# Optimization experiments

Hardware: AMD Instinct MI355X
Metric: run time of the kernel (lower is better)

Reference implementation:

```python
import jax, jax.numpy as jnp
from jax import lax
import numpy as np

D_MODEL = 1024
BATCH = 16
SEQ = 2048
DEPTH = 4
DEC_BATCH = 4
DEC_SEQ = 4096

GRID_W = 64
BRANCH_W = 256
N_BRANCH = 4
HEAD_DIM = 64
ATTN_SCALE = HEAD_DIM ** -0.5
NA_HEADS = BRANCH_W // HEAD_DIM
NA_KH = 8
NA_KW = 16
NA_QB = 16
NA_KSPAN = 32
HG_HEADS = 4
HG_DK = BRANCH_W // HG_HEADS
HG_CHUNK = 64
SG_GROUPS = 4
SG_CHUNK = 128
DIL_HEADS = BRANCH_W // HEAD_DIM
DIL_CONFIGS = ((128, 1), (512, 4), (2048, 16))
D_FF = -(-8 * D_MODEL // (3 * 256)) * 256
IN_SIZES = (3 * BRANCH_W,
            BRANCH_W, BRANCH_W, BRANCH_W, BRANCH_W, BRANCH_W,
            2 * BRANCH_W,
            3 * BRANCH_W)
IN_WIDTH = sum(IN_SIZES)
NEG = -1e30
EPS = 1e-6


def _rms_norm(x, g):
    xf = x.astype(jnp.float32)
    y = xf * lax.rsqrt(jnp.mean(xf * xf, axis=-1, keepdims=True) + EPS)
    return (y * g.astype(jnp.float32)).astype(x.dtype)


def _heads(t, n):
    return t.reshape(t.shape[0], t.shape[1], n, -1)


def _alibi_slopes(n):
    start = 2.0 ** (-8.0 / n)
    return np.array([start ** (h + 1) for h in range(n)], np.float32)


def _neighbourhood_attention(q, k, v, rpb):
    B, L, H, hd = q.shape
    rows = L // GRID_W
    kh = min(NA_KH, rows)
    ncb = GRID_W // NA_QB
    r = np.arange(rows)
    row_idx = np.clip(r - kh // 2, 0, rows - kh)[:, None] + np.arange(kh)[None, :]
    qcol = np.arange(GRID_W).reshape(ncb, NA_QB)
    col0 = np.clip(np.arange(ncb) * NA_QB - NA_KW // 2, 0, GRID_W - NA_KSPAN)
    col_idx = col0[:, None] + np.arange(NA_KSPAN)[None, :]
    win0 = np.clip(qcol - NA_KW // 2, 0, GRID_W - NA_KW)
    kc = col_idx[:, None, :]
    col_valid = (kc >= win0[..., None]) & (kc < win0[..., None] + NA_KW)
    row_off = row_idx - r[:, None] + NA_KH - 1
    col_off = np.clip(kc - qcol[..., None], -(NA_KW - 1), NA_KW - 1) + NA_KW - 1
    bias = rpb[:, row_off[:, None, None, :, None], col_off[None, :, :, None, :]]
    bias = jnp.where(col_valid[None, None, :, :, None, :], bias.astype(jnp.float32), NEG)
    qg = q.reshape(B, rows, ncb, NA_QB, H, hd)
    kg = k.reshape(B, rows, GRID_W, H, hd)[:, row_idx][:, :, :, col_idx]
    vg = v.reshape(B, rows, GRID_W, H, hd)[:, row_idx][:, :, :, col_idx]
    s = jnp.einsum('brnqhd,brknjhd->bhrnqkj', qg, kg, preferred_element_type=jnp.float32) * ATTN_SCALE + bias[None]
    p = jax.nn.softmax(s.reshape(B, H, rows, ncb, NA_QB, kh * NA_KSPAN), axis=-1).reshape(s.shape)
    o = jnp.einsum('bhrnqkj,brknjhd->brnqhd', p.astype(v.dtype), vg)
    return o.reshape(B, L, H, hd)


def _hgrn2_scan(q, k, logf, v):
    B, L, H, dk = q.shape
    dv = v.shape[-1]
    C = HG_CHUNK
    nc = L // C

    def chunks(t):
        return t.reshape(B, nc, C, H, t.shape[-1]).transpose(1, 0, 3, 2, 4)

    qc, kc, gc, vc = chunks(q), chunks(k), chunks(logf), chunks(v)
    A = jnp.cumsum(gc, axis=3)
    lower = np.tril(np.ones((C, C), bool))[:, :, None]

    def step(S, inp):
        qi, ki, ai, vi = inp
        diff = ai[:, :, :, None, :] - ai[:, :, None, :, :]
        decay = jnp.where(lower, jnp.exp(jnp.where(lower, diff, 0.0)), 0.0)
        att = jnp.einsum('bhti,bhtsi,bhsi->bhts', qi, decay, ki)
        o = jnp.einsum('bhts,bhsj->bhtj', att, vi) + jnp.einsum('bhti,bhij->bhtj', qi * jnp.exp(ai), S)
        a_last = ai[:, :, -1, :]
        k_dec = ki * jnp.exp(a_last[:, :, None, :] - ai)
        S = S * jnp.exp(a_last)[..., None] + jnp.einsum('bhsi,bhsj->bhij', k_dec, vi)
        return S, o

    S0 = jnp.zeros((B, H, dk, dv), jnp.float32)
    _, o = lax.scan(step, S0, (qc, kc, A, vc))
    return o.transpose(1, 0, 3, 2, 4).reshape(B, L, H, dv)


def _hgrn2_bidirectional(f_fwd, f_bwd, q_pre, i_pre, g_pre, lb, gnorm):
    B, L, _ = q_pre.shape
    f32 = jnp.float32
    q = jax.nn.silu(_heads(q_pre, HG_HEADS).astype(f32))
    v = _heads(i_pre, HG_HEADS).astype(f32)

    def gates(f_pre, lbd):
        x = _heads(f_pre, HG_HEADS).astype(f32)
        lbd = lbd.reshape(HG_HEADS, HG_DK)
        f = lbd + (1.0 - lbd) * jax.nn.sigmoid(x)
        kk = (1.0 - lbd) * jax.nn.sigmoid(-x)
        return kk, jnp.log(f)

    k_f, lf_f = gates(f_fwd, lb[0])
    k_b, lf_b = gates(f_bwd, lb[1])
    flip = lambda t: jnp.flip(t, axis=1)
    o = _hgrn2_scan(q, k_f, lf_f, v) + flip(_hgrn2_scan(flip(q), flip(k_b), flip(lf_b), flip(v)))
    o = o * lax.rsqrt(jnp.mean(o * o, axis=-1, keepdims=True) + EPS)
    return o.reshape(B, L, BRANCH_W) * gnorm.astype(f32) * jax.nn.silu(g_pre.astype(f32))


def _spatial_gating(uv, ln_g, ln_b, w_s, b_s):
    B, L, _ = uv.shape
    z = jax.nn.gelu(uv.astype(jnp.float32))
    u, v = jnp.split(z, 2, axis=-1)
    mu = jnp.mean(v, axis=-1, keepdims=True)
    var = jnp.mean(jnp.square(v - mu), axis=-1, keepdims=True)
    v = (v - mu) * lax.rsqrt(var + EPS) * ln_g.astype(jnp.float32) + ln_b.astype(jnp.float32)
    v = v.reshape(B, L // SG_CHUNK, SG_CHUNK, SG_GROUPS, BRANCH_W // SG_GROUPS)
    mixed = jnp.einsum('gts,bnsgc->bntgc', w_s.astype(jnp.float32), v) + b_s.astype(jnp.float32).T[:, :, None]
    return u * mixed.reshape(B, L, BRANCH_W)


def _dilated_group(q, k, v, half, dil, slopes):
    B, L, H, hd = q.shape
    n = L // dil
    blk = half // dil
    nb = -(-n // blk)
    n_pad = nb * blk

    def to_classes(t):
        return t.reshape(B, n, dil, H, hd).transpose(0, 2, 3, 1, 4)

    pad_q = ((0, 0), (0, 0), (0, 0), (0, n_pad - n), (0, 0))
    pad_k = ((0, 0), (0, 0), (0, 0), (blk, n_pad - n + blk), (0, 0))
    qc = jnp.pad(to_classes(q), pad_q).reshape(B, dil, H, nb, blk, hd)

    def key_windows(t):
        tb = jnp.pad(to_classes(t), pad_k).reshape(B, dil, H, nb + 2, blk, hd)
        return jnp.concatenate([tb[:, :, :, :-2], tb[:, :, :, 1:-1], tb[:, :, :, 2:]], axis=4)

    kw, vw = key_windows(k), key_windows(v)
    qi = np.arange(n_pad).reshape(nb, blk)
    ki = (np.arange(nb)[:, None] - 1) * blk + np.arange(3 * blk)[None, :]
    step = ki[:, None, :] - qi[:, :, None]
    valid = (np.abs(step) <= blk) & (ki[:, None, :] >= 0) & (ki[:, None, :] < n)
    dist = (np.abs(step) * dil).astype(np.float32)
    bias = jnp.where(valid[None], -slopes[:, None, None, None] * dist[None], NEG)
    s = jnp.einsum('bchnqd,bchnkd->bchnqk', qc, kw, preferred_element_type=jnp.float32) * ATTN_SCALE + bias[None, None]
    m = jnp.max(s, axis=-1)
    e = jnp.exp(s - m[..., None])
    den = jnp.sum(e, axis=-1)
    o = jnp.einsum('bchnqk,bchnkd->bchnqd', e, vw.astype(jnp.float32)) / den[..., None]

    def from_classes(t):
        t = t.reshape(B, dil, H, n_pad, *t.shape[5:])[:, :, :, :n]
        t = jnp.moveaxis(t, 3, 1)
        return t.reshape(B, L, H, *t.shape[4:])

    return from_classes(o), from_classes(m), from_classes(den)


def _dilated_attention(q, k, v):
    slopes = jnp.asarray(_alibi_slopes(DIL_HEADS))
    outs, maxes, dens = [], [], []
    for window, dil in DIL_CONFIGS:
        o, m, d = _dilated_group(q, k, v, window // 2, dil, slopes)
        outs.append(o); maxes.append(m); dens.append(d)
    ms = jnp.stack(maxes)
    wts = jnp.stack(dens) * jnp.exp(ms - jnp.max(ms, axis=0))
    wts = wts / jnp.sum(wts, axis=0)
    return jnp.einsum('gblh,gblhd->blhd', wts, jnp.stack(outs))


def _token_mixer(h, w_in, w_gate, b_gate, w_branch, w_o, na_rpb, lb, hg_gnorm, sg_ln_g, sg_ln_b, sg_w, sg_b):
    B, L, _ = h.shape
    proj = h @ w_in
    cuts = [int(i) for i in np.cumsum(IN_SIZES)[:-1]]
    na_qkv, hg_ff, hg_fb, hg_q, hg_i, hg_g, sg_uv, dl_qkv = jnp.split(proj, cuts, axis=-1)
    nq, nk, nv = jnp.split(na_qkv, 3, axis=-1)
    y_na = _neighbourhood_attention(_heads(nq, NA_HEADS), _heads(nk, NA_HEADS), _heads(nv, NA_HEADS), na_rpb)
    y_hg = _hgrn2_bidirectional(hg_ff, hg_fb, hg_q, hg_i, hg_g, lb, hg_gnorm)
    y_sg = _spatial_gating(sg_uv, sg_ln_g, sg_ln_b, sg_w, sg_b)
    dq, dk, dv = jnp.split(dl_qkv, 3, axis=-1)
    y_dl = _dilated_attention(_heads(dq, DIL_HEADS), _heads(dk, DIL_HEADS), _heads(dv, DIL_HEADS))
    branches = (y_na.reshape(B, L, BRANCH_W), y_hg, y_sg, y_dl.reshape(B, L, BRANCH_W))
    merged = jnp.zeros_like(h)
    for bi in range(N_BRANCH):
        gate = jax.nn.sigmoid(h @ w_gate[bi] + b_gate[bi])
        merged = merged + gate * (branches[bi].astype(h.dtype) @ w_branch[bi])
    return merged @ w_o


def _swiglu(h, wg, wu, wd):
    return (jax.nn.silu(h @ wg) * (h @ wu)) @ wd


def _trunk(x, c, w_ada, b_ada, g_norm_mix, g_norm_ffn, w_in, w_gate, b_gate, w_branch, w_o,
           na_rpb, hg_lb, hg_gnorm, sg_ln_g, sg_ln_b, sg_w, sg_b, w_ffn_gate, w_ffn_up, w_ffn_down, g_final):
    lb_soft = jax.nn.softmax(hg_lb.astype(jnp.float32), axis=1)
    lower_bounds = jnp.cumsum(lb_soft, axis=1) - lb_soft[:, :1]
    cs = jax.nn.silu(c)
    for l in range(DEPTH):
        mod = cs @ w_ada[l] + b_ada[l]
        sh1, sc1, g1, sh2, sc2, g2 = [m[:, None, :] for m in jnp.split(mod, 6, axis=-1)]
        h = _rms_norm(x, g_norm_mix[l]) * (1 + sc1) + sh1
        y = _token_mixer(h, w_in[l], w_gate[l], b_gate[l], w_branch[l], w_o[l], na_rpb[l], lower_bounds[:, l],
                         hg_gnorm[l], sg_ln_g[l], sg_ln_b[l], sg_w[l], sg_b[l])
        x = x + (g1 * y).astype(x.dtype)
        h = _rms_norm(x, g_norm_ffn[l]) * (1 + sc2) + sh2
        x = x + (g2 * _swiglu(h, w_ffn_gate[l], w_ffn_up[l], w_ffn_down[l])).astype(x.dtype)
    return _rms_norm(x, g_final)


def setup_inputs(seed: int = 0) -> dict:
    key = jax.random.key(seed)
    ks = jax.random.split(key, 32)
    nrm = lambda i, shape, s: jax.random.normal(ks[i], shape, jnp.float32) * s
    D = D_MODEL
    return {
        "x_prompt": nrm(0, (BATCH, SEQ, D), 1.0),
        "x_sample": nrm(1, (DEC_BATCH, DEC_SEQ, D), 1.0),
        "c_prompt": nrm(2, (BATCH, D), 1.0),
        "c_sample": nrm(3, (DEC_BATCH, D), 1.0),
        "w_ada": nrm(4, (DEPTH, D, 6 * D), 0.5 * D ** -0.5),
        "b_ada": nrm(5, (DEPTH, 6 * D), 0.01),
        "g_norm_mix": 1.0 + nrm(6, (DEPTH, D), 0.1),
        "g_norm_ffn": 1.0 + nrm(7, (DEPTH, D), 0.1),
        "w_in": nrm(8, (DEPTH, D, IN_WIDTH), D ** -0.5),
        "w_gate": nrm(9, (DEPTH, N_BRANCH, D, D), D ** -0.5),
        "b_gate": nrm(10, (DEPTH, N_BRANCH, D), 0.01),
        "w_branch": nrm(11, (DEPTH, N_BRANCH, BRANCH_W, D), BRANCH_W ** -0.5),
# ... rest of the reference not shown
```

## Files before the change

kernel.hip:

```cpp
#include <hip/hip_runtime.h>
#include <hip/hip_cooperative_groups.h>
#include <cstdio>
#include <cstdint>
namespace cg = cooperative_groups;

#define LAS __attribute__((address_space(3)))
typedef unsigned short bf16_t;
typedef short bf16x8 __attribute__((ext_vector_type(8)));
typedef float f32x4 __attribute__((ext_vector_type(4)));
typedef unsigned u32x4 __attribute__((ext_vector_type(4)));
typedef unsigned u32x2 __attribute__((ext_vector_type(2)));

constexpr int DM = 1024, TC = 16384, NCHUNK = 3, NIN = 3328, DFF = 2816, NLAYER = 4, NB = 20;
constexpr int P_NAQ = 0, P_NAK = 256, P_NAV = 512, P_FF = 768, P_FB = 1024, P_HQ = 1280, P_HI = 1536, P_HGATE = 1792, P_SU = 2048, P_SV = 2304, P_DQ = 2560, P_DK = 2816, P_DV = 3072;
constexpr float EPSV = 1e-6f;
constexpr int LDS_BYTES = 163840;
constexpr int NTHR = 512;

constexpr size_t OFF_CTL = 0;
constexpr size_t OFF_MOD = 16384;
constexpr size_t SZ_MOD = (size_t)NB * NLAYER * 6144 * 4;
constexpr size_t OFF_MODP = OFF_MOD + SZ_MOD;
constexpr size_t OFF_WIN = OFF_MODP + 8 * SZ_MOD;
constexpr size_t OFF_WG = OFF_WIN + (size_t)NLAYER * NIN * DM * 2;
constexpr size_t OFF_WB = OFF_WG + (size_t)NLAYER * 4 * DM * DM * 2;
constexpr size_t OFF_WO = OFF_WB + (size_t)NLAYER * DM * DM * 2;
constexpr size_t OFF_WGU = OFF_WO + (size_t)NLAYER * DM * DM * 2;
constexpr size_t OFF_WD = OFF_WGU + (size_t)NLAYER * 2 * DFF * DM * 2;
constexpr size_t OFF_SGW = OFF_WD + (size_t)NLAYER * DM * DFF * 2;
constexpr size_t OFF_H = OFF_SGW + (size_t)NLAYER * 4 * 128 * 128 * 2;
constexpr size_t OFF_P = OFF_H + (size_t)TC * DM * 2;
constexpr size_t OFF_BR = OFF_P + (size_t)TC * NIN * 2;
constexpr size_t OFF_MG = OFF_BR + (size_t)TC * DM * 2;
constexpr size_t OFF_HGST = OFF_MG + (size_t)TC * DM * 2;
constexpr size_t OFF_HGD = OFF_HGST + (size_t)256 * 8 * 4096 * 4;
constexpr size_t WS_END = OFF_HGD + (size_t)256 * 8 * 64 * 4;
constexpr size_t MERGE_SCR_PER_BLOCK = 131072 + 262144;

struct Params {
    const float* in[24];
    float* out;
    unsigned char* ws;
};

__device__ __forceinline__ unsigned pk2(float lo, float hi) { unsigned r; asm("v_cvt_pk_bf16_f32 %0, %1, %2" : "=v"(r) : "v"(lo), "v"(hi)); return r; }
__device__ __forceinline__ bf16_t f2bf(float f) { return (bf16_t)(pk2(f, 0.f) & 0xffffu); }
__device__ __forceinline__ float bf2f(unsigned b) { return __uint_as_float(b << 16); }
__device__ __forceinline__ float bflo(unsigned w) { return __uint_as_float(w << 16); }
__device__ __forceinline__ float bfhi(unsigned w) { return __uint_as_float(w & 0xffff0000u); }
__device__ __forceinline__ float sigmoidf_(float x) { return 1.f / (1.f + __expf(-x)); }
__device__ __forceinline__ float siluf_(float x) { return x * sigmoidf_(x); }
__device__ __forceinline__ float gelu_tanh(float x) { return x * sigmoidf_(1.5957691216f * (x + 0.044715f * x * x * x)); }
__device__ __forceinline__ float wave_sum(float v) {
#pragma unroll
    for (int o = 1; o < 64; o <<= 1) v += __shfl_xor(v, o);
    return v;
}
__device__ __forceinline__ int opaque_tid() { int t = threadIdx.x; asm volatile("" : "+v"(t)); return t; }
#define MFMA16(a, b, c) __builtin_amdgcn_mfma_f32_16x16x32_bf16((a), (b), (c), 0, 0, 0)

__device__ __forceinline__ int chunk_L(int ck) { return ck < 2 ? 2048 : 4096; }
__device__ __forceinline__ int chunk_bbase(int ck) { return ck * 8; }

namespace pg8 {
constexpr int BM = 256, BK = 64, HALF = 128, HTB = HALF * BK * 2, STAGE_BYTES = 8 * HTB, NXCD = 8, WGM = 8;
__host__ __device__ __forceinline__ int lds_byte(int r, int c) { const int st = (r >> 4) * 2 + (c >> 5), rr = r & 15, cc = c & 31, ob = rr * 64 + cc * 2; return st * 1024 + (ob ^ (((ob >> 9) & 1) << 5)); }
__host__ __device__ __forceinline__ void stage_rc(int b, int& R, int& C) { const int st = b / 1024, sb = b % 1024, swz = sb ^ (((sb >> 9) & 1) << 5); R = (st >> 1) * 16 + swz / 64; C = (st & 1) * 32 + (swz % 64) / 2; }
__host__ __device__ __forceinline__ int perm32(int rho) { const int n = rho >> 4, i = rho & 15; return 8 * (i >> 2) + 4 * n + (i & 3); }

struct Unit { const char* a; const char* b; int nt; int pm, pn, kind; };

struct TileOrder {
    int nM, nN, nwg, G, c;
    __device__ __forceinline__ void init(int nM_, int nN_, int G_, int c_) { nM = nM_; nN = nN_; nwg = nM * nN; G = G_; c = c_; }
    __device__ __forceinline__ bool tile(int i, int& pm, int& pn) const {
        const long L = (long)i * G + c; if (L >= nwg) return false;
        int wgid = (int)L; { const int q = nwg / NXCD, r = nwg % NXCD, xcd = wgid % NXCD, off = wgid / NXCD; wgid = (xcd < r ? xcd * (q + 1) : r * (q + 1) + (xcd - r) * q) + off; }
        const int nig = WGM * nN, gid = wgid / nig, fm = gid * WGM, gsz = (nM - fm) < WGM ? (nM - fm) : WGM;
        pm = fm + ((wgid % nig) % gsz); pn = (wgid % nig) / gsz; return true;
    }
};

template <class Epi, class Sched>
__device__ __forceinline__ void gemm_phase(LAS unsigned char* lds, const int lda, const int ldb, const Sched& S, const Epi& E) {
    const int tid = opaque_tid(), wid = __builtin_amdgcn_readfirstlane(tid >> 6), lane = tid & 63, wr = wid >> 2, wc = wid & 3, fr = lane & 15, fq = lane >> 4;
    unsigned voffA[2], voffB[2];
#pragma unroll
    for (int i = 0; i < 2; ++i) { int R, C; stage_rc(tid * 16 + i * 8192, R, C); const int Rb = Epi::PERM ? ((R & ~31) + perm32(R & 31)) : R;
        voffA[i] = (unsigned)(R * lda + C) * 2u; voffB[i] = (unsigned)(Rb * ldb + C) * 2u; }
    const size_t kstep = (size_t)(BK * 2);
    const size_t hstepA = (size_t)HALF * lda * 2, hstepB = (size_t)HALF * ldb * 2;
    const unsigned ldsw = (unsigned)wid * 1024u;
    const int aoff = lds_byte(wr * 64 + fr, fq * 8), boff = lds_byte(wc * 32 + fr, fq * 8);
#define PG8_SA(b, h) (((b) * 2 + (h)) * HTB)
#define PG8_SB(b, h) ((4 + (b) * 2 + (h)) * HTB)
#define PG8_STAGE(bufoff, gbase, voff) do { _Pragma("unroll") for (int _i = 0; _i < 2; ++_i) \
        __builtin_amdgcn_global_load_lds((const unsigned*)((const char*)(gbase) + (voff)[_i]), (LAS unsigned*)(lds + (bufoff) + ldsw + _i * 8192), 16, 0, 0); } while (0)
#define PG8_LDA(dst, b, h) do { _Pragma("unroll") for (int m = 0; m < 4; ++m) _Pragma("unroll") for (int k = 0; k < 2; ++k) dst[m][k] = *(const LAS bf16x8*)(lds + PG8_SA(b, h) + aoff + m * 2048 + k * 1024); } while (0)
#define PG8_LDB(dst, b, h) do { _Pragma("unroll") for (int n = 0; n < 2; ++n) _Pragma("unroll") for (int k = 0; k < 2; ++k) dst[n][k] = *(const LAS bf16x8*)(lds + PG8_SB(b, h) + boff + n * 2048 + k * 1024); } while (0)
#define PG8_MMA(ai, bj, At, Bt) do { __builtin_amdgcn_s_setprio(1); _Pragma("unroll") for (int m = 0; m < 4; ++m) _Pragma("unroll") for (int n = 0; n < 2; ++n) _Pragma("unroll") for (int k = 0; k < 2; ++k) \
        acc[ai][bj][m][n] = __builtin_amdgcn_mfma_f32_16x16x32_bf16(Bt[n][k], At[m][k], acc[ai][bj][m][n], 0, 0, 0); __builtin_amdgcn_s_setprio(0); } while (0)
#define PG8_WAIT_V(n) asm volatile("s_waitcnt vmcnt(" #n ")" ::: "memory")
#define PG8_WAIT_L(n) asm volatile("s_waitcnt lgkmcnt(" #n ")" ::: "memory")
#define PG8_BAR __builtin_amdgcn_s_barrier()
#define PG8_SCHED __builtin_amdgcn_sched_barrier(0)
    Unit cur, nxt; int ui = 0;
    if (!S.next(0, cur)) return;
    f32x4 acc[2][2][4][2];
#pragma unroll
    for (int a = 0; a < 2; ++a)
#pragma unroll
        for (int b = 0; b < 2; ++b)
#pragma unroll
            for (int m = 0; m < 4; ++m)
#pragma unroll
                for (int n = 0; n < 2; ++n) acc[a][b][m][n] = (f32x4){0.f, 0.f, 0.f, 0.f};
    bf16x8 At[4][2], B0[2][2], B1[2][2];
    const char* cA = cur.a; const char* cB = cur.b;
    PG8_STAGE(PG8_SB(0, 0), cB, voffB); PG8_STAGE(PG8_SA(0, 0), cA, voffA); PG8_STAGE(PG8_SB(0, 1), cB + hstepB, voffB); PG8_STAGE(PG8_SA(0, 1), cA + hstepA, voffA);
    if (wr == 1) PG8_BAR;
// ... 47 lines not shown
#undef PG8_LDA
#undef PG8_LDB
#undef PG8_MMA
#undef PG8_WAIT_V
#undef PG8_WAIT_L
#undef PG8_BAR
#undef PG8_SCHED
}
}
using pg8::Unit;

struct SchedStd {
    pg8::TileOrder to; const char* A; const char* B; size_t atile, btile; int nt; int skip_pn;
    __device__ __forceinline__ bool next(int i, Unit& u) const {
        int pm, pn; if (!to.tile(i, pm, pn)) return false;
        pn += (pn >= skip_pn) ? 1 : 0;
        u.pm = pm; u.pn = pn; u.kind = 0; u.nt = nt; u.a = A + (size_t)pm * atile; u.b = B + (size_t)pn * btile; return true;
    }
};
struct SchedOne {
    const char* A; const char* B; int nt, pm, pn;
    __device__ __forceinline__ bool next(int i, Unit& u) const { if (i > 0) return false; u.pm = pm; u.pn = pn; u.kind = 0; u.nt = nt; u.a = A; u.b = B; return true; }
};
struct SchedMerge {
    pg8::TileOrder to; const char* H; const char* BR; const char* WG; const char* WB;
    __device__ __forceinline__ bool next(int i, Unit& u) const {
        int pm, pn; if (!to.tile(i >> 3, pm, pn)) return false;
        const int sub = i & 7, bi = sub >> 1;
        u.pm = pm; u.pn = pn; u.kind = sub;
        if (sub & 1) { u.nt = 16; u.a = H + (size_t)pm * (256 * DM * 2); u.b = WG + (size_t)bi * (DM * DM * 2) + (size_t)pn * (256 * DM * 2); }
        else { u.nt = 4; u.a = BR + (size_t)pm * (256 * DM * 2) + bi * 512; u.b = WB + (size_t)pn * (256 * DM * 2) + bi * 512; }
        return true;
    }
};

struct EpiProj {
    static constexpr bool PERM = true;
    bf16_t* O; int ldc;
    __device__ __forceinline__ void operator()(const f32x4 (&acc)[2][2][4][2], const Unit& u, int wr, int wc, int fr, int fq) const {
        const int row0 = u.pm * 256 + wr * 64 + fr, col0 = u.pn * 256 + wc * 32 + 8 * fq;
#pragma unroll
        for (int ai = 0; ai < 2; ++ai)
#pragma unroll
            for (int m = 0; m < 4; ++m) { bf16_t* rowp = O + (size_t)(row0 + ai * 128 + m * 16) * ldc + col0;
#pragma unroll
                for (int bj = 0; bj < 2; ++bj) { const f32x4 v0 = acc[ai][bj][m][0], v1 = acc[ai][bj][m][1];
                    u32x4 o; o.x = pk2(v0[0], v0[1]); o.y = pk2(v0[2], v0[3]); o.z = pk2(v1[0], v1[1]); o.w = pk2(v1[2], v1[3]);
                    *(u32x4*)(rowp + bj * 128) = o; } }
    }
};
struct EpiAct {
    static constexpr bool PERM = true;
    bf16_t* O;
    __device__ __forceinline__ void operator()(const f32x4 (&acc)[2][2][4][2], const Unit& u, int wr, int wc, int fr, int fq) const {
        const int row0 = u.pm * 256 + wr * 64 + fr, col0 = u.pn * 128 + wc * 32 + 8 * fq;
#pragma unroll
        for (int ai = 0; ai < 2; ++ai)
#pragma unroll
            for (int m = 0; m < 4; ++m) { bf16_t* rowp = O + (size_t)(row0 + ai * 128 + m * 16) * DFF + col0;
                float r[8];
#pragma unroll
                for (int n = 0; n < 2; ++n)
#pragma unroll
                    for (int j = 0; j < 4; ++j) { const float g = acc[ai][0][m][n][j], up = acc[ai][1][m][n][j]; r[n * 4 + j] = siluf_(g) * up; }
                u32x4 o; o.x = pk2(r[0], r[1]); o.y = pk2(r[2], r[3]); o.z = pk2(r[4], r[5]); o.w = pk2(r[6], r[7]);
                *(u32x4*)rowp = o; }
    }
};
struct EpiRes {
    static constexpr bool PERM = false;
    float* X; const float* gm; int L; int bbase;
    __device__ __forceinline__ void operator()(const f32x4 (&acc)[2][2][4][2], const Unit& u, int wr, int wc, int fr, int fq) const {
        const int row0 = u.pm * 256 + wr * 64 + fr, col0 = u.pn * 256 + wc * 32 + 4 * fq;
        const int b = bbase + (u.pm * 256) / L;
        const float* g = gm + (size_t)b * (NLAYER * 6144) + col0;
        f32x4 gv[2][2];
#pragma unroll
        for (int bj = 0; bj < 2; ++bj)
#pragma unroll
            for (int n = 0; n < 2; ++n) gv[bj][n] = *(const f32x4*)(g + bj * 128 + n * 16);
#pragma unroll
        for (int ai = 0; ai < 2; ++ai)
#pragma unroll
            for (int m = 0; m < 4; ++m) { float* rowp = X + (size_t)(row0 + ai * 128 + m * 16) * DM + col0;
#pragma unroll
                for (int bj = 0; bj < 2; ++bj)
#pragma unroll
                    for (int n = 0; n < 2; ++n) { f32x4* p = (f32x4*)(rowp + bj * 128 + n * 16); const f32x4 x = *p; *p = x + gv[bj][n] * acc[ai][bj][m][n]; } }
    }
};
struct EpiMerge {
    static constexpr bool PERM = true;
    bf16_t* MG; const float* bgate;
    unsigned char* scr;
    __device__ __forceinline__ void operator()(const f32x4 (&acc)[2][2][4][2], const Unit& u, int wr, int wc, int fr, int fq) const {
        const int tid = opaque_tid(), bi = u.kind >> 1;
        unsigned char* pbp = scr + tid * 16;
        unsigned char* pmp = scr + 131072 + tid * 16;
        if ((u.kind & 1) == 0) {
#pragma unroll
            for (int bj = 0; bj < 2; ++bj)
#pragma unroll
                for (int ai = 0; ai < 2; ++ai)
#pragma unroll
                    for (int m = 0; m < 4; ++m) { const f32x4 v0 = acc[ai][bj][m][0], v1 = acc[ai][bj][m][1];
                        u32x4 o; o.x = pk2(v0[0], v0[1]); o.y = pk2(v0[2], v0[3]); o.z = pk2(v1[0], v1[1]); o.w = pk2(v1[2], v1[3]);
                        *(u32x4*)pbp = o; pbp += 8192; asm volatile("" : "+v"(pbp)); }
        } else {
            const int row0 = u.pm * 256 + wr * 64 + fr, col0 = u.pn * 256 + wc * 32 + 8 * fq;
            const float* bg = bgate + bi * DM + col0;
            bf16_t* mgp = MG + (size_t)row0 * DM + col0;
#pragma unroll
            for (int bj = 0; bj < 2; ++bj) {
                const f32x4 b0 = *(const f32x4*)(bg + bj * 128), b1 = *(const f32x4*)(bg + bj * 128 + 4);
#pragma unroll
                for (int ai = 0; ai < 2; ++ai)
#pragma unroll
                    for (int m = 0; m < 4; ++m) {
                        const u32x4 pv = *(const u32x4*)pbp; pbp += 8192; asm volatile("" : "+v"(pbp));
                        const f32x4 a0 = acc[ai][bj][m][0] + b0, a1 = acc[ai][bj][m][1] + b1;
                        f32x4 r0, r1;
                        r0[0] = sigmoidf_(a0[0]) * bflo(pv.x); r0[1] = sigmoidf_(a0[1]) * bfhi(pv.x); r0[2] = sigmoidf_(a0[2]) * bflo(pv.y); r0[3] = sigmoidf_(a0[3]) * bfhi(pv.y);
                        r1[0] = sigmoidf_(a1[0]) * bflo(pv.z); r1[1] = sigmoidf_(a1[1]) * bfhi(pv.z); r1[2] = sigmoidf_(a1[2]) * bflo(pv.w); r1[3] = sigmoidf_(a1[3]) * bfhi(pv.w);
                        if (bi > 0) { r0 += *(const f32x4*)pmp; r1 += *(const f32x4*)(pmp + 8192); }
                        if (bi < 3) { *(f32x4*)pmp = r0; *(f32x4*)(pmp + 8192) = r1; }
                        else { u32x4 o; o.x = pk2(r0[0], r0[1]); o.y = pk2(r0[2], r0[3]); o.z = pk2(r1[0], r1[1]); o.w = pk2(r1[2], r1[3]);
                            bf16_t* q = mgp + (size_t)(ai * 128 + m * 16) * DM + bj * 128; asm volatile("" : "+v"(q));
                            *(u32x4*)q = o; }
                        pmp += 16384; asm volatile("" : "+v"(pmp)); }
            }
        }
    }
};

__device__ __forceinline__ void transpose_item(const float* W, int N, int k0, int n0, bf16_t* dst  , int ldwt, LAS float* scr, int lane) {
#pragma unroll 8
    for (int i = 0; i < 32; ++i) { const int kk = 2 * i + (lane >> 5); scr[kk * 33 + (lane & 31)] = W[(size_t)(k0 + kk) * N + n0 + (lane & 31)]; }
    __builtin_amdgcn_wave_barrier();
    const int c = lane & 7;
#pragma unroll
    for (int j = 0; j < 4; ++j) { const int n = (lane >> 3) + 8 * j; const LAS float* s = scr + (8 * c) * 33 + n;
        u32x4 o; o.x = pk2(s[0 * 33], s[1 * 33]); o.y = pk2(s[2 * 33], s[3 * 33]); o.z = pk2(s[4 * 33], s[5 * 33]); o.w = pk2(s[6 * 33], s[7 * 33]);
        *(u32x4*)(dst + (size_t)n * ldwt + 8 * c) = o; }
    __builtin_amdgcn_wave_barrier();
}

__device__ __forceinline__ void phase_prologue(const Params& p, LAS unsigned char* lds) {
    const int tid = opaque_tid(), lane = tid & 63, wave = tid >> 6;
    unsigned char* ws = p.ws;
    {
        LAS float* scr = (LAS float*)(lds + wave * 8704);
        const int gw = blockIdx.x * 8 + wave, NGW = gridDim.x * 8;
        constexpr int I_IN = 16 * (NIN / 32), I_G = 4 * 16 * 32, I_B = 4 * 4 * 32, I_O = 16 * 32, I_F = 16 * (DFF / 32), I_D = (DFF / 64) * 32;
        constexpr int PER_LAYER = I_IN + I_G + I_B + I_O + 2 * I_F + I_D;
        for (int it = gw; it < NLAYER * PER_LAYER; it += NGW) {
            const int l = it / PER_LAYER; int r = it % PER_LAYER;
            if (r < I_IN) { const int nb = r % (NIN / 32), kb = r / (NIN / 32);
                transpose_item(p.in[8] + (size_t)l * DM * NIN, NIN, 64 * kb, 32 * nb, (bf16_t*)(ws + OFF_WIN) + ((size_t)l * NIN + 32 * nb) * DM + 64 * kb, DM, scr, lane); continue; }
            r -= I_IN;
            if (r < I_G) { const int bi = r / 512, rr = r % 512, nb = rr % 32, kb = rr / 32;
                transpose_item(p.in[9] + ((size_t)l * 4 + bi) * DM * DM, DM, 64 * kb, 32 * nb, (bf16_t*)(ws + OFF_WG) + (((size_t)l * 4 + bi) * DM + 32 * nb) * DM + 64 * kb, DM, scr, lane); continue; }
            r -= I_G;
            if (r < I_B) { const int bi = r / 128, rr = r % 128, nb = rr % 32, kb = rr / 32;
                transpose_item(p.in[11] + ((size_t)l * 4 + bi) * 256 * DM, DM, 64 * kb, 32 * nb, (bf16_t*)(ws + OFF_WB) + ((size_t)l * DM + 32 * nb) * DM + bi * 256 + 64 * kb, DM, scr, lane); continue; }
            r -= I_B;
            if (r < I_O) { const int nb = r % 32, kb = r / 32;
                transpose_item(p.in[12] + (size_t)l * DM * DM, DM, 64 * kb, 32 * nb, (bf16_t*)(ws + OFF_WO) + ((size_t)l * DM + 32 * nb) * DM + 64 * kb, DM, scr, lane); continue; }
            r -= I_O;
            if (r < 2 * I_F) { const int which = r / I_F, rr = r % I_F, nb = rr % (DFF / 32), kb = rr / (DFF / 32);
                const int n0 = 32 * nb, row = (n0 >> 7) * 256 + (n0 & 127) + which * 128;
                transpose_item(p.in[which ? 21 : 20] + (size_t)l * DM * DFF, DFF, 64 * kb, n0, (bf16_t*)(ws + OFF_WGU) + ((size_t)l * 2 * DFF + row) * DM + 64 * kb, DM, scr, lane); continue; }
            r -= 2 * I_F;
            { const int nb = r % 32, kb = r / 32;
                transpose_item(p.in[22] + (size_t)l * DFF * DM, DM, 64 * kb, 32 * nb, (bf16_t*)(ws + OFF_WD) + ((size_t)l * DM + 32 * nb) * DFF + 64 * kb, DFF, scr, lane); }
        }
    }
    {
        const float* src = p.in[18]; bf16_t* dst = (bf16_t*)(ws + OFF_SGW);
        for (int i = blockIdx.x * NTHR + tid; i < NLAYER * 4 * 128 * 128 / 4; i += gridDim.x * NTHR) {
            const f32x4 v = *(const f32x4*)(src + 4 * (size_t)i); u32x2 o; o.x = pk2(v[0], v[1]); o.y = pk2(v[2], v[3]); *(u32x2*)(dst + 4 * (size_t)i) = o; }
    }
    __syncthreads();
    {
        LAS float* cs = (LAS float*)lds;
        float* modp = (float*)(ws + OFF_MODP);
        for (int it = blockIdx.x; it < NLAYER * 12 * 8; it += gridDim.x) {
            const int ks = it & 7, nb = (it >> 3) % 12, l = it / 96;
            __syncthreads();
            for (int e = tid; e < 128 * NB; e += NTHR) { const int kk = e / NB, b = e % NB;
                const float c = b < 16 ? p.in[2][b * DM + 128 * ks + kk] : p.in[3][(b - 16) * DM + 128 * ks + kk];
                cs[kk * NB + b] = siluf_(c); }
            __syncthreads();
            const int n = nb * 512 + tid;
            const float* w = p.in[4] + ((size_t)l * DM + 128 * ks) * 6144 + n;
            float a[NB];
#pragma unroll
            for (int b = 0; b < NB; ++b) a[b] = 0.f;
#pragma unroll 4
            for (int kk = 0; kk < 128; ++kk) { const float wv = w[(size_t)kk * 6144];
#pragma unroll
                for (int b4 = 0; b4 < NB / 4; ++b4) { const f32x4 c4 = *(const LAS f32x4*)(cs + kk * NB + 4 * b4);
                    a[4 * b4 + 0] += c4[0] * wv; a[4 * b4 + 1] += c4[1] * wv; a[4 * b4 + 2] += c4[2] * wv; a[4 * b4 + 3] += c4[3] * wv; } }
#pragma unroll
            for (int b = 0; b < NB; ++b) modp[(((size_t)ks * NB + b) * NLAYER + l) * 6144 + n] = a[b];
        }
    }
}
__device__ __forceinline__ void phase_mod_reduce(const Params& p) {
    const float* modp = (const float*)(p.ws + OFF_MODP); float* mod = (float*)(p.ws + OFF_MOD);
    constexpr int NMOD = NB * NLAYER * 6144;
    for (int i = blockIdx.x * NTHR + opaque_tid(); i < NMOD; i += gridDim.x * NTHR) {
        const int n = i % 6144, l = (i / 6144) % NLAYER;
        float s = p.in[5][l * 6144 + n];
#pragma unroll
        for (int ks = 0; ks < 8; ++ks) s += modp[(size_t)ks * NMOD + i];
        mod[i] = s;
    }
}

__device__ __forceinline__ void phase_norm_mod(const float* xsrc, float* copy_to, bf16_t* H, const float* g, const float* mod_sh, const float* mod_sc, int L, int bbase) {
    const int tid = opaque_tid(), lane = tid & 63, gw = blockIdx.x * 8 + (tid >> 6), NGW = gridDim.x * 8;
    for (int row = gw; row < TC; row += NGW) {
        const int b = bbase + row / L;
        const f32x4* xr = (const f32x4*)(xsrc + (size_t)row * DM) + lane;
        f32x4 v[4]; float s = 0.f;
#pragma unroll
        for (int j = 0; j < 4; ++j) { v[j] = xr[64 * j]; s += (v[j][0] * v[j][0] + v[j][1] * v[j][1]) + (v[j][2] * v[j][2] + v[j][3] * v[j][3]); }
        const float rstd = rsqrtf(wave_sum(s) * (1.f / DM) + EPSV);
        if (copy_to) { f32x4* cr = (f32x4*)(copy_to + (size_t)row * DM) + lane;
#pragma unroll
            for (int j = 0; j < 4; ++j) cr[64 * j] = v[j]; }
        const f32x4* gr = (const f32x4*)g + lane;
        const f32x4* shr = (const f32x4*)(mod_sh + (size_t)b * (NLAYER * 6144)) + lane;
        const f32x4* scr = (const f32x4*)(mod_sc + (size_t)b * (NLAYER * 6144)) + lane;
        u32x2* o = (u32x2*)(H + (size_t)row * DM) + lane;
#pragma unroll
        for (int j = 0; j < 4; ++j) { const f32x4 gg = gr[64 * j], sh = shr[64 * j], sc = scr[64 * j];
            const f32x4 y = v[j] * rstd * gg * (sc + 1.f) + sh;
            u32x2 w; w.x = pk2(y[0], y[1]); w.y = pk2(y[2], y[3]); o[64 * j] = w; }
    }
}
__device__ __forceinline__ void phase_final_norm(float* X, const float* g) {
    const int tid = opaque_tid(), lane = tid & 63, gw = blockIdx.x * 8 + (tid >> 6), NGW = gridDim.x * 8;
    for (int row = gw; row < TC; row += NGW) {
        f32x4* xr = (f32x4*)(X + (size_t)row * DM) + lane;
        f32x4 v[4]; float s = 0.f;
#pragma unroll
        for (int j = 0; j < 4; ++j) { v[j] = xr[64 * j]; s += (v[j][0] * v[j][0] + v[j][1] * v[j][1]) + (v[j][2] * v[j][2] + v[j][3] * v[j][3]); }
        const float rstd = rsqrtf(wave_sum(s) * (1.f / DM) + EPSV);
        const f32x4* gr = (const f32x4*)g + lane;
#pragma unroll
        for (int j = 0; j < 4; ++j) xr[64 * j] = v[j] * rstd * gr[64 * j];
    }
}

struct AttnState { f32x4 o[4]; float m, l; };
constexpr int VT_LD = 40;
constexpr int VT_BYTES = 64 * VT_LD * 2;
struct KVRegs { bf16x8 k[2][2]; u32x4 v[4]; };
template <class TokK, class TokV>
__device__ __forceinline__ void kv_load(KVRegs& kv, const bf16_t* P, int kcol, int vcol, int lane, int fq, const TokK& tok_k, const TokV& tok_v) {
#pragma unroll
    for (int t = 0; t < 2; ++t) { const bf16_t* kp = P + (size_t)tok_k(t) * NIN + kcol + 8 * fq; kv.k[t][0] = *(const bf16x8*)kp; kv.k[t][1] = *(const bf16x8*)(kp + 32); }
#pragma unroll
    for (int i = 0; i < 4; ++i) { const int pc = lane + 64 * i, key = pc >> 3, ch = pc & 7; kv.v[i] = *(const u32x4*)(P + (size_t)tok_v(key) * NIN + vcol + 8 * ch); }
}
__device__ __forceinline__ void attn_stage_v(LAS bf16_t* vt, const KVRegs& kv, int lane) {
#pragma unroll
    for (int i = 0; i < 4; ++i) { const int pc = lane + 64 * i, key = pc >> 3, ch = pc & 7;
        const u32x4 v = kv.v[i];
        const int slot = 8 * ((key & 15) >> 2) + 4 * (key >> 4) + (key & 3);
        LAS bf16_t* d = vt + ch * VT_LD + slot;
        d[0 * 8 * VT_LD] = (bf16_t)(v.x & 0xffffu); d[1 * 8 * VT_LD] = (bf16_t)(v.x >> 16);
        d[2 * 8 * VT_LD] = (bf16_t)(v.y & 0xffffu); d[3 * 8 * VT_LD] = (bf16_t)(v.y >> 16);
        d[4 * 8 * VT_LD] = (bf16_t)(v.z & 0xffffu); d[5 * 8 * VT_LD] = (bf16_t)(v.z >> 16);
        d[6 * 8 * VT_LD] = (bf16_t)(v.w & 0xffffu); d[7 * 8 * VT_LD] = (bf16_t)(v.w >> 16); }
}
__device__ __forceinline__ void attn_softmax(AttnState& st, const float (&s)[2][4], const bool (&valid)[2][4], bf16x8& pfo, float& alpha) {
    float mx = fmaxf(fmaxf(fmaxf(s[0][0], s[0][1]), fmaxf(s[0][2], s[0][3])), fmaxf(fmaxf(s[1][0], s[1][1]), fmaxf(s[1][2], s[1][3])));
    mx = fmaxf(mx, __shfl_xor(mx, 16)); mx = fmaxf(mx, __shfl_xor(mx, 32));
    const float mn = fmaxf(st.m, mx); alpha = __expf(st.m - mn);
    float pv[2][4]; float ps = 0.f;
#pragma unroll
    for (int t = 0; t < 2; ++t)
#pragma unroll
        for (int r = 0; r < 4; ++r) { pv[t][r] = valid[t][r] ? __expf(s[t][r] - mn) : 0.f; ps += pv[t][r]; }
    st.m = mn; st.l = st.l * alpha + ps;
    union { bf16x8 v; unsigned u[4]; } pf;
    pf.u[0] = pk2(pv[0][0], pv[0][1]); pf.u[1] = pk2(pv[0][2], pv[0][3]); pf.u[2] = pk2(pv[1][0], pv[1][1]); pf.u[3] = pk2(pv[1][2], pv[1][3]);
    pfo = pf.v;
}
__device__ __forceinline__ void attn_pv(AttnState& st, const bf16x8 pf, const float alpha, const LAS bf16_t* vt, int fr, int fq) {
#pragma unroll
    for (int dt = 0; dt < 4; ++dt) {
        const bf16x8 vf = *(const LAS bf16x8*)(vt + ((fr & 7) * 8 + 2 * dt + (fr >> 3)) * VT_LD + 8 * fq);
        st.o[dt] = st.o[dt] * alpha;
        st.o[dt] = MFMA16(vf, pf, st.o[dt]);
    }
}
__device__ __forceinline__ void attn_qk(f32x4 (&sacc)[2], const KVRegs& kv, const bf16x8 (&qf)[2]) {
#pragma unroll
    for (int t = 0; t < 2; ++t) { sacc[t] = (f32x4){0.f, 0.f, 0.f, 0.f};
#pragma unroll
        for (int ks = 0; ks < 2; ++ks) sacc[t] = MFMA16(kv.k[t][ks], qf[ks], sacc[t]); }
}

__device__ __forceinline__ void na_item(int item, const bf16_t* P, bf16_t* BR, const float* rpb  , int L, LAS unsigned char* lds) {
    const int tid = opaque_tid(), lane = tid & 63, wave = tid >> 6, fr = lane & 15, fq = lane >> 4;
    const int rr = item, n = wave & 3, h0 = 2 * (wave >> 2);
    const int rows = L >> 6, seq = rr / rows, r = rr % rows, seqbase = seq * L;
    const int r0 = min(max(r - 4, 0), rows - 8);
    LAS bf16_t* vt[2] = {(LAS bf16_t*)(lds + (2 * wave) * VT_BYTES), (LAS bf16_t*)(lds + (2 * wave + 1) * VT_BYTES)};
    const int qtok = seqbase + r * 64 + 16 * n + fr;
    const int col0 = min(max(16 * n - 8, 0), 32), qcol = 16 * n + fr, win0 = min(max(qcol - 8, 0), 48);
    bf16x8 qf[2][2]; AttnState st[2]; KVRegs cur[2];
#pragma unroll
    for (int c = 0; c < 2; ++c) {
#pragma unroll
        for (int ks = 0; ks < 2; ++ks) qf[c][ks] = *(const bf16x8*)(P + (size_t)qtok * NIN + P_NAQ + 64 * (h0 + c) + 32 * ks + 8 * fq);
#pragma unroll
        for (int dt = 0; dt < 4; ++dt) st[c].o[dt] = (f32x4){0.f, 0.f, 0.f, 0.f};
        st[c].m = -1e30f; st[c].l = 0.f;
        const int rowtok = seqbase + r0 * 64 + col0;
        kv_load(cur[c], P, P_NAK + 64 * (h0 + c), P_NAV + 64 * (h0 + c), lane, fq, [&](int t) { return rowtok + 16 * t + fr; }, [&](int key) { return rowtok + key; });
    }
    for (int kr = 0; kr < 8; ++kr) {
        const int krow = r0 + kr;
        KVRegs nxt[2];
        { const int rowtok = seqbase + min(krow + 1, r0 + 7) * 64 + col0;
#pragma unroll
          for (int c = 0; c < 2; ++c) kv_load(nxt[c], P, P_NAK + 64 * (h0 + c), P_NAV + 64 * (h0 + c), lane, fq, [&](int t) { return rowtok + 16 * t + fr; }, [&](int key) { return rowtok + key; }); }
        float bias[2][2][4]; bool valid[2][4];
#pragma unroll
        for (int t = 0; t < 2; ++t)
#pragma unroll
            for (int g = 0; g < 4; ++g) { const int kc = col0 + 16 * t + 4 * fq + g; valid[t][g] = (kc >= win0) && (kc < win0 + 16);
                const int bi = (h0 * 15 + (krow - r + 7)) * 31 + min(max(kc - qcol + 15, 0), 30);
                bias[0][t][g] = rpb[bi]; bias[1][t][g] = rpb[bi + 15 * 31]; }
        attn_stage_v(vt[0], cur[0], lane); attn_stage_v(vt[1], cur[1], lane);
        __builtin_amdgcn_wave_barrier();
        bf16x8 pf[2]; float alpha[2];
#pragma unroll
        for (int c = 0; c < 2; ++c) {
            f32x4 sacc[2]; attn_qk(sacc, cur[c], qf[c]);
            float sc[2][4];
#pragma unroll
            for (int t = 0; t < 2; ++t)
#pragma unroll
                for (int g = 0; g < 4; ++g) sc[t][g] = valid[t][g] ? sacc[t][g] * 0.125f + bias[c][t][g] : -1e30f;
            attn_softmax(st[c], sc, valid, pf[c], alpha[c]);
        }
#pragma unroll
        for (int c = 0; c < 2; ++c) attn_pv(st[c], pf[c], alpha[c], vt[c], fr, fq);
        __builtin_amdgcn_wave_barrier();
        cur[0] = nxt[0]; cur[1] = nxt[1];
    }
#pragma unroll
    for (int c = 0; c < 2; ++c) {
        float l = st[c].l; l += __shfl_xor(l, 16); l += __shfl_xor(l, 32);
        const float inv = 1.f / l;
        bf16_t* orow = BR + (size_t)qtok * DM + 0 + 64 * (h0 + c) + 4 * fq;
#pragma unroll
        for (int dt = 0; dt < 4; ++dt) { u32x2 o; o.x = pk2(st[c].o[dt][0] * inv, st[c].o[dt][1] * inv); o.y = pk2(st[c].o[dt][2] * inv, st[c].o[dt][3] * inv); *(u32x2*)(orow + 16 * dt) = o; }
    }
}

constexpr int DL_OLD = 68;
constexpr int DL_O_OFF = 16 * VT_BYTES;
constexpr int DL_M_OFF = DL_O_OFF + 256 * DL_OLD * 4;
constexpr int DL_L_OFF = DL_M_OFF + 1024;
__device__ __forceinline__ void dl_item(int item, const bf16_t* P, bf16_t* BR, int L, LAS unsigned char* lds) {
    const int tid = opaque_tid(), lane = tid & 63, wave = tid >> 6, fr = lane & 15, fq = lane >> 4;
    const int sp = item >> 2, h = item & 3;
    const int t0 = sp * 256, seq = t0 / L, seqbase = seq * L, p0 = t0 - seqbase;
    LAS bf16_t* vt[2] = {(LAS bf16_t*)(lds + (2 * wave) * VT_BYTES), (LAS bf16_t*)(lds + (2 * wave + 1) * VT_BYTES)};
    LAS float* OL = (LAS float*)(lds + DL_O_OFF); LAS float* ML = (LAS float*)(lds + DL_M_OFF); LAS float* LL = (LAS float*)(lds + DL_L_OFF);
    __syncthreads();
    for (int e = tid; e < 256 * DL_OLD; e += NTHR) OL[e] = 0.f;
    if (tid < 256) { ML[tid] = -1e30f; LL[tid] = 0.f; }
    __syncthreads();
    const float slope = (h == 0) ? 0.25f : (h == 1) ? 0.0625f : (h == 2) ? 0.015625f : 0.00390625f;
    const int kcol = P_DK + 64 * h, vcol = P_DV + 64 * h;
    for (int cfg = 0; cfg < 3; ++cfg) {
        const int dsh = 2 * cfg, n = L >> dsh;
        int rC[2], subC[2], j0C[2], qjC[2];
        bf16x8 qf[2][2]; AttnState st[2]; KVRegs cur[2];
#pragma unroll
        for (int c = 0; c < 2; ++c) {
            const int qt = 2 * wave + c;
            rC[c] = (cfg == 0) ? 0 : (cfg == 1) ? (qt >> 2) : qt;
            subC[c] = (cfg == 0) ? qt : (cfg == 1) ? (qt & 3) : 0;
            j0C[c] = (p0 >> dsh) + 16 * subC[c]; qjC[c] = j0C[c] + fr;
            const int qtok = seqbase + (qjC[c] << dsh) + rC[c];
#pragma unroll
            for (int ks = 0; ks < 2; ++ks) qf[c][ks] = *(const bf16x8*)(P + (size_t)qtok * NIN + P_DQ + 64 * h + 32 * ks + 8 * fq);
#pragma unroll
            for (int dt = 0; dt < 4; ++dt) st[c].o[dt] = (f32x4){0.f, 0.f, 0.f, 0.f};
            st[c].m = -1e30f; st[c].l = 0.f;
        }
        int s_lo = 0, s_hi = 5;
        while (s_lo < 4 && j0C[1] - 64 + 32 * s_lo + 32 <= 0) ++s_lo;
        while (s_hi > s_lo + 1 && j0C[0] - 64 + 32 * (s_hi - 1) >= n) --s_hi;
#pragma unroll
        for (int c = 0; c < 2; ++c) { const int kb = j0C[c] - 64 + 32 * s_lo, rr_ = rC[c];
            kv_load(cur[c], P, kcol, vcol, lane, fq, [&](int t) { const int kj = min(max(kb + 16 * t + fr, 0), n - 1); return seqbase + (kj << dsh) + rr_; },
                    [&](int key) { const int kj = min(max(kb + key, 0), n - 1); return seqbase + (kj << dsh) + rr_; }); }
        for (int sx = s_lo; sx < s_hi; ++sx) {
            KVRegs nxt[2];
#pragma unroll
            for (int c = 0; c < 2; ++c) { const int kb2 = j0C[c] - 64 + 32 * min(sx + 1, s_hi - 1), rr_ = rC[c];
                kv_load(nxt[c], P, kcol, vcol, lane, fq, [&](int t) { const int kj = min(max(kb2 + 16 * t + fr, 0), n - 1); return seqbase + (kj << dsh) + rr_; },
                        [&](int key) { const int kj = min(max(kb2 + key, 0), n - 1); return seqbase + (kj << dsh) + rr_; }); }
            attn_stage_v(vt[0], cur[0], lane); attn_stage_v(vt[1], cur[1], lane);
            __builtin_amdgcn_wave_barrier();
            bf16x8 pf[2]; float alpha[2];
#pragma unroll
            for (int c = 0; c < 2; ++c) {
                const int kb = j0C[c] - 64 + 32 * sx;
                f32x4 sacc[2]; attn_qk(sacc, cur[c], qf[c]);
                float sc[2][4]; bool valid[2][4];
#pragma unroll
                for (int t = 0; t < 2; ++t)
#pragma unroll
                    for (int g = 0; g < 4; ++g) { const int kj = kb + 16 * t + 4 * fq + g; const int dist = abs(kj - qjC[c]);
                        const bool v = (dist <= 64) && (kj >= 0) && (kj < n);
                        valid[t][g] = v; sc[t][g] = v ? sacc[t][g] * 0.125f - slope * (float)(dist << dsh) : -1e30f; }
                attn_softmax(st[c], sc, valid, pf[c], alpha[c]);
            }
#pragma unroll
            for (int c = 0; c < 2; ++c) attn_pv(st[c], pf[c], alpha[c], vt[c], fr, fq);
            __builtin_amdgcn_wave_barrier();
            cur[0] = nxt[0]; cur[1] = nxt[1];
        }
#pragma unroll
        for (int c = 0; c < 2; ++c) {
            float l = st[c].l; l += __shfl_xor(l, 16); l += __shfl_xor(l, 32);
            const int ql = ((16 * subC[c] + fr) << dsh) + rC[c];
            const float mo = ML[ql], lo = LL[ql], mn = fmaxf(mo, st[c].m), a = __expf(mo - mn), b = __expf(st[c].m - mn);
            LAS float* orow = OL + ql * DL_OLD + 4 * fq;
#pragma unroll
            for (int dt = 0; dt < 4; ++dt) { f32x4 ov = *(LAS f32x4*)(orow + 16 * dt); ov = ov * a + st[c].o[dt] * b; *(LAS f32x4*)(orow + 16 * dt) = ov; }
            __builtin_amdgcn_wave_barrier();
            if (fq == 0) { ML[ql] = mn; LL[ql] = lo * a + l * b; }
            __builtin_amdgcn_wave_barrier();
        }
        __syncthreads();
    }
    for (int e = tid; e < 256 * 8; e += NTHR) { const int ql = e >> 3, c8 = e & 7;
        const float inv = 1.f / LL[ql]; const LAS float* orow = OL + ql * DL_OLD + 8 * c8;
        const f32x4 a = *(const LAS f32x4*)orow, b = *(const LAS f32x4*)(orow + 4);
        u32x4 o; o.x = pk2(a[0] * inv, a[1] * inv); o.y = pk2(a[2] * inv, a[3] * inv); o.z = pk2(b[0] * inv, b[1] * inv); o.w = pk2(b[2] * inv, b[3] * inv);
        *(u32x4*)(BR + (size_t)(t0 + ql) * DM + 768 + 64 * h + 8 * c8) = o; }
}

constexpr int SG_WLD = 136, SG_VLD = 136;
// ... 471 lines not shown
```

Baseline: 12.18 ms.

## Use transposed LDS reads for V, bf16 merge scratch, and batched epilogue loads

V tiles are now staged row-major with plain 128-bit LDS stores and read with ds_read_tr16_b64, which replaces the scalar 16-bit scatter stores. The gated-merge partial sums are kept as bf16 instead of fp32, which halves that scratch buffer, and all eight partial and branch values are loaded up front before use. The residual epilogue groups its X loads ahead of its stores, the weight-transpose loop issues all 32 global loads before writing LDS, and a modulation GEMV loop is unrolled further. Rounding the running merge sum to bf16 at each branch step adds extra rounding error, and the larger batched loads raise register pressure.

Result: faster. 11.49 ms (-5.6%).

```diff
diff --git a/kernel.hip b/kernel.hip
--- a/kernel.hip
+++ b/kernel.hip
@@ -35,7 +35,7 @@
 constexpr size_t OFF_HGST = OFF_MG + (size_t)TC * DM * 2;
 constexpr size_t OFF_HGD = OFF_HGST + (size_t)256 * 8 * 4096 * 4;
 constexpr size_t WS_END = OFF_HGD + (size_t)256 * 8 * 64 * 4;
-constexpr size_t MERGE_SCR_PER_BLOCK = 131072 + 262144;
+constexpr size_t MERGE_SCR_PER_BLOCK = 131072 + 131072;
 
 struct Params {
     const float* in[24];
@@ -249,11 +249,21 @@
 #pragma unroll
         for (int ai = 0; ai < 2; ++ai)
 #pragma unroll
-            for (int m = 0; m < 4; ++m) { float* rowp = X + (size_t)(row0 + ai * 128 + m * 16) * DM + col0;
-#pragma unroll
-                for (int bj = 0; bj < 2; ++bj)
-#pragma unroll
-                    for (int n = 0; n < 2; ++n) { f32x4* p = (f32x4*)(rowp + bj * 128 + n * 16); const f32x4 x = *p; *p = x + gv[bj][n] * acc[ai][bj][m][n]; } }
+            for (int mh = 0; mh < 2; ++mh) {
+                f32x4 xv[2][2][2];
+#pragma unroll
+                for (int mm = 0; mm < 2; ++mm) { const float* rowp = X + (size_t)(row0 + ai * 128 + (2 * mh + mm) * 16) * DM + col0;
+#pragma unroll
+                    for (int bj = 0; bj < 2; ++bj)
+#pragma unroll
+                        for (int n = 0; n < 2; ++n) xv[mm][bj][n] = *(const f32x4*)(rowp + bj * 128 + n * 16); }
+#pragma unroll
+                for (int mm = 0; mm < 2; ++mm) { float* rowp = X + (size_t)(row0 + ai * 128 + (2 * mh + mm) * 16) * DM + col0;
+#pragma unroll
+                    for (int bj = 0; bj < 2; ++bj)
+#pragma unroll
+                        for (int n = 0; n < 2; ++n) *(f32x4*)(rowp + bj * 128 + n * 16) = xv[mm][bj][n] + gv[bj][n] * acc[ai][bj][2 * mh + mm][n]; }
+            }
     }
 };
 struct EpiMerge {
@@ -261,9 +271,9 @@
     bf16_t* MG; const float* bgate;
     unsigned char* scr;
     __device__ __forceinline__ void operator()(const f32x4 (&acc)[2][2][4][2], const Unit& u, int wr, int wc, int fr, int fq) const {
-        const int tid = opaque_tid(), bi = u.kind >> 1;
+        const int tid = threadIdx.x, bi = u.kind >> 1;
         unsigned char* pbp = scr + tid * 16;
-        unsigned char* pmp = scr + 131072 + tid * 16;
+        asm volatile("" : "+v"(pbp));
         if ((u.kind & 1) == 0) {
 #pragma unroll
             for (int bj = 0; bj < 2; ++bj)
@@ -272,7 +282,7 @@
 #pragma unroll
                     for (int m = 0; m < 4; ++m) { const f32x4 v0 = acc[ai][bj][m][0], v1 = acc[ai][bj][m][1];
                         u32x4 o; o.x = pk2(v0[0], v0[1]); o.y = pk2(v0[2], v0[3]); o.z = pk2(v1[0], v1[1]); o.w = pk2(v1[2], v1[3]);
-                        *(u32x4*)pbp = o; pbp += 8192; asm volatile("" : "+v"(pbp)); }
+                        *(u32x4*)(pbp + ((bj * 2 + ai) * 4 + m) * 8192) = o; }
         } else {
             const int row0 = u.pm * 256 + wr * 64 + fr, col0 = u.pn * 256 + wc * 32 + 8 * fq;
             const float* bg = bgate + bi * DM + col0;
@@ -280,29 +290,34 @@
 #pragma unroll
             for (int bj = 0; bj < 2; ++bj) {
                 const f32x4 b0 = *(const f32x4*)(bg + bj * 128), b1 = *(const f32x4*)(bg + bj * 128 + 4);
+                u32x4 pv[8], pp[8];
+#pragma unroll
+                for (int k = 0; k < 8; ++k) { pv[k] = *(const u32x4*)(pbp + (bj * 8 + k) * 8192);
+                    pp[k] = (bi > 0) ? *(const u32x4*)(pbp + 131072 + (bj * 8 + k) * 8192) : (u32x4){0u, 0u, 0u, 0u}; }
 #pragma unroll
                 for (int ai = 0; ai < 2; ++ai)
 #pragma unroll
-                    for (int m = 0; m < 4; ++m) {
-                        const u32x4 pv = *(const u32x4*)pbp; pbp += 8192; asm volatile("" : "+v"(pbp));
+                    for (int m = 0; m < 4; ++m) { const int k = ai * 4 + m;
                         const f32x4 a0 = acc[ai][bj][m][0] + b0, a1 = acc[ai][bj][m][1] + b1;
                         f32x4 r0, r1;
-                        r0[0] = sigmoidf_(a0[0]) * bflo(pv.x); r0[1] = sigmoidf_(a0[1]) * bfhi(pv.x); r0[2] = sigmoidf_(a0[2]) * bflo(pv.y); r0[3] = sigmoidf_(a0[3]) * bfhi(pv.y);
-                        r1[0] = sigmoidf_(a1[0]) * bflo(pv.z); r1[1] = sigmoidf_(a1[1]) * bfhi(pv.z); r1[2] = sigmoidf_(a1[2]) * bflo(pv.w); r1[3] = sigmoidf_(a1[3]) * bfhi(pv.w);
-                        if (bi > 0) { r0 += *(const f32x4*)pmp; r1 += *(const f32x4*)(pmp + 8192); }
-                        if (bi < 3) { *(f32x4*)pmp = r0; *(f32x4*)(pmp + 8192) = r1; }
-                        else { u32x4 o; o.x = pk2(r0[0], r0[1]); o.y = pk2(r0[2], r0[3]); o.z = pk2(r1[0], r1[1]); o.w = pk2(r1[2], r1[3]);
-                            bf16_t* q = mgp + (size_t)(ai * 128 + m * 16) * DM + bj * 128; asm volatile("" : "+v"(q));
-                            *(u32x4*)q = o; }
-                        pmp += 16384; asm volatile("" : "+v"(pmp)); }
+                        r0[0] = sigmoidf_(a0[0]) * bflo(pv[k].x) + bflo(pp[k].x); r0[1] = sigmoidf_(a0[1]) * bfhi(pv[k].x) + bfhi(pp[k].x);
+                        r0[2] = sigmoidf_(a0[2]) * bflo(pv[k].y) + bflo(pp[k].y); r0[3] = sigmoidf_(a0[3]) * bfhi(pv[k].y) + bfhi(pp[k].y);
+                        r1[0] = sigmoidf_(a1[0]) * bflo(pv[k].z) + bflo(pp[k].z); r1[1] = sigmoidf_(a1[1]) * bfhi(pv[k].z) + bfhi(pp[k].z);
+                        r1[2] = sigmoidf_(a1[2]) * bflo(pv[k].w) + bflo(pp[k].w); r1[3] = sigmoidf_(a1[3]) * bfhi(pv[k].w) + bfhi(pp[k].w);
+                        u32x4 o; o.x = pk2(r0[0], r0[1]); o.y = pk2(r0[2], r0[3]); o.z = pk2(r1[0], r1[1]); o.w = pk2(r1[2], r1[3]);
+                        if (bi < 3) *(u32x4*)(pbp + 131072 + (bj * 8 + k) * 8192) = o;
+                        else *(u32x4*)(mgp + (size_t)(ai * 128 + m * 16) * DM + bj * 128) = o; }
             }
         }
     }
 };
 
 __device__ __forceinline__ void transpose_item(const float* W, int N, int k0, int n0, bf16_t* dst  , int ldwt, LAS float* scr, int lane) {
-#pragma unroll 8
-    for (int i = 0; i < 32; ++i) { const int kk = 2 * i + (lane >> 5); scr[kk * 33 + (lane & 31)] = W[(size_t)(k0 + kk) * N + n0 + (lane & 31)]; }
+    float tv[32];
+#pragma unroll
+    for (int i = 0; i < 32; ++i) tv[i] = W[(size_t)(k0 + 2 * i + (lane >> 5)) * N + n0 + (lane & 31)];
+#pragma unroll
+    for (int i = 0; i < 32; ++i) scr[(2 * i + (lane >> 5)) * 33 + (lane & 31)] = tv[i];
     __builtin_amdgcn_wave_barrier();
     const int c = lane & 7;
 #pragma unroll
@@ -363,7 +378,7 @@
             float a[NB];
 #pragma unroll
             for (int b = 0; b < NB; ++b) a[b] = 0.f;
-#pragma unroll 4
+#pragma unroll 16
             for (int kk = 0; kk < 128; ++kk) { const float wv = w[(size_t)kk * 6144];
 #pragma unroll
                 for (int b4 = 0; b4 < NB / 4; ++b4) { const f32x4 c4 = *(const LAS f32x4*)(cs + kk * NB + 4 * b4);
@@ -422,8 +437,7 @@
 }
 
 struct AttnState { f32x4 o[4]; float m, l; };
-constexpr int VT_LD = 40;
-constexpr int VT_BYTES = 64 * VT_LD * 2;
+constexpr int VT_BYTES = 5120;
 struct KVRegs { bf16x8 k[2][2]; u32x4 v[4]; };
 template <class TokK, class TokV>
 __device__ __forceinline__ void kv_load(KVRegs& kv, const bf16_t* P, int kcol, int vcol, int lane, int fq, const TokK& tok_k, const TokV& tok_v) {
@@ -432,16 +446,11 @@
 #pragma unroll
     for (int i = 0; i < 4; ++i) { const int pc = lane + 64 * i, key = pc >> 3, ch = pc & 7; kv.v[i] = *(const u32x4*)(P + (size_t)tok_v(key) * NIN + vcol + 8 * ch); }
 }
+constexpr int VROW = 72;
+typedef short v4s_t __attribute__((ext_vector_type(4)));
 __device__ __forceinline__ void attn_stage_v(LAS bf16_t* vt, const KVRegs& kv, int lane) {
 #pragma unroll
-    for (int i = 0; i < 4; ++i) { const int pc = lane + 64 * i, key = pc >> 3, ch = pc & 7;
-        const u32x4 v = kv.v[i];
-        const int slot = 8 * ((key & 15) >> 2) + 4 * (key >> 4) + (key & 3);
-        LAS bf16_t* d = vt + ch * VT_LD + slot;
-        d[0 * 8 * VT_LD] = (bf16_t)(v.x & 0xffffu); d[1 * 8 * VT_LD] = (bf16_t)(v.x >> 16);
-        d[2 * 8 * VT_LD] = (bf16_t)(v.y & 0xffffu); d[3 * 8 * VT_LD] = (bf16_t)(v.y >> 16);
-        d[4 * 8 * VT_LD] = (bf16_t)(v.z & 0xffffu); d[5 * 8 * VT_LD] = (bf16_t)(v.z >> 16);
-        d[6 * 8 * VT_LD] = (bf16_t)(v.w & 0xffffu); d[7 * 8 * VT_LD] = (bf16_t)(v.w >> 16); }
+    for (int i = 0; i < 4; ++i) { const int pc = lane + 64 * i, key = pc >> 3, ch = pc & 7; *(LAS u32x4*)(vt + key * VROW + 8 * ch) = kv.v[i]; }
 }
 __device__ __forceinline__ void attn_softmax(AttnState& st, const float (&s)[2][4], const bool (&valid)[2][4], bf16x8& pfo, float& alpha) {
     float mx = fmaxf(fmaxf(fmaxf(s[0][0], s[0][1]), fmaxf(s[0][2], s[0][3])), fmaxf(fmaxf(s[1][0], s[1][1]), fmaxf(s[1][2], s[1][3])));
@@ -458,9 +467,12 @@
     pfo = pf.v;
 }
 __device__ __forceinline__ void attn_pv(AttnState& st, const bf16x8 pf, const float alpha, const LAS bf16_t* vt, int fr, int fq) {
+    const LAS bf16_t* base = vt + (4 * fq + (fr >> 2)) * VROW + 4 * (fr & 3);
 #pragma unroll
     for (int dt = 0; dt < 4; ++dt) {
-        const bf16x8 vf = *(const LAS bf16x8*)(vt + ((fr & 7) * 8 + 2 * dt + (fr >> 3)) * VT_LD + 8 * fq);
+        const v4s_t a0 = __builtin_amdgcn_ds_read_tr16_b64_v4i16((LAS v4s_t*)(base + 16 * dt));
+        const v4s_t a1 = __builtin_amdgcn_ds_read_tr16_b64_v4i16((LAS v4s_t*)(base + 16 * VROW + 16 * dt));
+        bf16x8 vf; vf[0] = a0[0]; vf[1] = a0[1]; vf[2] = a0[2]; vf[3] = a0[3]; vf[4] = a1[0]; vf[5] = a1[1]; vf[6] = a1[2]; vf[7] = a1[3];
         st.o[dt] = st.o[dt] * alpha;
         st.o[dt] = MFMA16(vf, pf, st.o[dt]);
     }
@@ -474,6 +486,7 @@
 
 __device__ __forceinline__ void na_item(int item, const bf16_t* P, bf16_t* BR, const float* rpb  , int L, LAS unsigned char* lds) {
     const int tid = opaque_tid(), lane = tid & 63, wave = tid >> 6, fr = lane & 15, fq = lane >> 4;
+    asm volatile("" : "+s"(item));
     const int rr = item, n = wave & 3, h0 = 2 * (wave >> 2);
     const int rows = L >> 6, seq = rr / rows, r = rr % rows, seqbase = seq * L;
     const int r0 = min(max(r - 4, 0), rows - 8);
@@ -538,6 +551,7 @@
 constexpr int DL_L_OFF = DL_M_OFF + 1024;
 __device__ __forceinline__ void dl_item(int item, const bf16_t* P, bf16_t* BR, int L, LAS unsigned char* lds) {
     const int tid = opaque_tid(), lane = tid & 63, wave = tid >> 6, fr = lane & 15, fq = lane >> 4;
+    asm volatile("" : "+s"(item));
     const int sp = item >> 2, h = item & 3;
     const int t0 = sp * 256, seq = t0 / L, seqbase = seq * L, p0 = t0 - seqbase;
     LAS bf16_t* vt[2] = {(LAS bf16_t*)(lds + (2 * wave) * VT_BYTES), (LAS bf16_t*)(lds + (2 * wave + 1) * VT_BYTES)};
```
